# Optimization experiments

Measured on AMD Instinct MI355X. Metric: run time of the kernel, lower is better.

Reference implementation:

```python
"""One inference step (1 trunk layer) of a hybrid decoder: parallel RWKV-7 time-mixing branch and
Conformer convolution branch on a shared RMS-normalised input. Both branches are Mamba-style widened
with SiLU gates, each is projected to D_MODEL, and the two are merged by per-channel sigmoid gates and
one output projection. A Gemma-3n per-layer input embedding is then added, followed by a final RMSNorm.

Inputs:
  x_prompt    (BATCH, SEQ, D_MODEL)           new sequences, positions 0..SEQ-1
  x_sample    (DEC_BATCH, DEC_SEQ, D_MODEL)   new tokens at positions PAST_LEN..PAST_LEN+DEC_SEQ-1
  state_shift (DEPTH, DEC_BATCH, SHIFT_W)     previous token's pre-shift projection row (RWKV columns)
  state_wkv   (DEPTH, DEC_BATCH, H_A, HEAD, HEAD)  RWKV-7 matrix state, [value_dim, key_dim]
  state_conv  (DEPTH, DEC_BATCH, CONV_K-1, D_B)    last CONV_K-1 GLU-output rows (depthwise conv input)
  p_prompt    (DEPTH, BATCH, SEQ, PLE_DIM), p_sample (DEPTH, DEC_BATCH, DEC_SEQ, PLE_DIM)
  followed by the weights (leading DEPTH axis) and final_g (D_MODEL,).
Output tuple:
  (y_prompt (BATCH, SEQ, D_MODEL), y_sample (DEC_BATCH, DEC_SEQ, D_MODEL),
   new_shift_prompt (DEPTH, BATCH, SHIFT_W), new_wkv_prompt (DEPTH, BATCH, H_A, HEAD, HEAD),
   new_conv_prompt (DEPTH, BATCH, CONV_K-1, D_B),
   new_shift_sample (DEPTH, DEC_BATCH, SHIFT_W), new_wkv_sample (DEPTH, DEC_BATCH, H_A, HEAD, HEAD),
   new_conv_sample (DEPTH, DEC_BATCH, CONV_K-1, D_B))
"""
import jax, jax.numpy as jnp
from jax import lax

D_MODEL = 2048
BATCH = 4
SEQ = 2048
DEPTH = 1
DEC_BATCH = 128
DEC_SEQ = 1

D_A = D_MODEL // 2
HEAD = 64
H_A = D_A // HEAD
LORA_W = 64
LORA_A = 64
D_B = D_MODEL // 2
CONV_K = 31
PLE_DIM = 256
SHIFT_W = 3 * D_A + LORA_W + LORA_A
N_IN = SHIFT_W + D_A + 2 * D_B + D_B + 2 * D_MODEL
RMS_EPS = 1e-6
LN_EPS = 1e-5
GN_EPS = 64e-5


def _rmsnorm(x, g):
    xf = x.astype(jnp.float32)
    xf = xf * lax.rsqrt(jnp.mean(xf * xf, axis=-1, keepdims=True) + RMS_EPS)
    return (xf * g.astype(jnp.float32)).astype(x.dtype)


def _wkv7_scan(S0, r, w, k, v, a, b):
    def step(S, inp):
        r_t, w_t, k_t, v_t, a_t, b_t = inp
        sa = jnp.einsum('bhij,bhj->bhi', S, a_t)
        S = S * w_t[:, :, None, :] + sa[..., None] * b_t[:, :, None, :] + v_t[..., None] * k_t[:, :, None, :]
        return S, jnp.einsum('bhij,bhj->bhi', S, r_t)
    seq = tuple(jnp.swapaxes(t.astype(jnp.float32), 0, 1) for t in (r, w, k, v, a, b))
    S, ys = lax.scan(step, S0.astype(jnp.float32), seq)
    return S, jnp.swapaxes(ys, 0, 1)


def _layer(x, p, shift_prev, wkv_prev, conv_prev, norm_g, w_in, shift_mu, w0, w_lora_b, a0, a_lora_b,
           k_k, k_a, r_k, lnx_g, lnx_b, w_proj_a, conv_w, conv_b, cln_g, cln_b, w_proj_b, w_out,
           w_ple, w_ple_gate):
    f32 = jnp.float32
    Bn, T, _ = x.shape
    dt = x.dtype
    xn = _rmsnorm(x, norm_g)
    proj = jnp.einsum('btd,dn->btn', xn, w_in)
    o1 = SHIFT_W
    o2 = o1 + D_A
    o3 = o2 + 2 * D_B
    o4 = o3 + D_B
    p_shift = proj[..., :o1]
    gate_a = proj[..., o1:o2]
    glu_in = proj[..., o2:o3]
    gate_b = proj[..., o3:o4]
    merge = proj[..., o4:]

    prev = jnp.concatenate([shift_prev[:, None].astype(dt), p_shift[:, :-1]], axis=1)
    xs = p_shift + shift_mu * (prev - p_shift)
    new_shift = p_shift[:, -1]
    r = xs[..., :D_A]
    k = xs[..., D_A:2 * D_A]
    v = xs[..., 2 * D_A:3 * D_A]
    xw = xs[..., 3 * D_A:3 * D_A + LORA_W]
    xa = xs[..., 3 * D_A + LORA_W:]
    w_log = -jax.nn.softplus(-(w0 + jnp.tanh(xw) @ w_lora_b).astype(f32)) - 0.5
    decay = jnp.exp(-jnp.exp(w_log))
    a = jax.nn.sigmoid((a0 + xa @ a_lora_b).astype(f32))
    hd = lambda t: t.reshape(Bn, T, H_A, HEAD)
    kk = hd(k.astype(f32) * k_k)
    kk = kk / jnp.maximum(jnp.sqrt(jnp.sum(kk * kk, axis=-1, keepdims=True)), 1e-12)
    kf = hd(k.astype(f32) * (1.0 + (a - 1.0) * k_a))
    rf = hd(r.astype(f32))
    vf = hd(v.astype(f32))
    S, o = _wkv7_scan(wkv_prev, rf, hd(decay), kf, vf, -kk, kk * hd(a))
    mu = jnp.mean(o, axis=-1, keepdims=True)
    var = jnp.mean(jnp.square(o - mu), axis=-1, keepdims=True)
    o = ((o - mu) * lax.rsqrt(var + GN_EPS)).reshape(Bn, T, D_A) * lnx_g + lnx_b
    bonus = jnp.sum(rf * kf * r_k, axis=-1, keepdims=True) * vf
    o = o + bonus.reshape(Bn, T, D_A)
    y_a = jnp.einsum('btc,cd->btd', (o * jax.nn.silu(gate_a.astype(f32))).astype(dt), w_proj_a)

    u = glu_in[..., :D_B] * jax.nn.sigmoid(glu_in[..., D_B:])
    ucat = jnp.concatenate([conv_prev.astype(dt), u], axis=1)
    c = lax.conv_general_dilated(ucat, conv_w[:, None, :].astype(dt), (1,), 'VALID',
                                 dimension_numbers=('NWC', 'WIO', 'NWC'),
                                 feature_group_count=D_B) + conv_b
    new_conv = ucat[:, -(CONV_K - 1):]
    cf = c.astype(f32)
    cm = jnp.mean(cf, axis=-1, keepdims=True)
    cv = jnp.mean(jnp.square(cf - cm), axis=-1, keepdims=True)
    cf = (cf - cm) * lax.rsqrt(cv + LN_EPS) * cln_g + cln_b
    cb = jax.nn.silu(cf) * jax.nn.silu(gate_b.astype(f32))
    y_b = jnp.einsum('btc,cd->btd', cb.astype(dt), w_proj_b)

    ga = merge[..., :D_MODEL]
    gb = merge[..., D_MODEL:]
    m = jax.nn.sigmoid(ga) * y_a + jax.nn.sigmoid(gb) * y_b
    h = x + jnp.einsum('btd,de->bte', m, w_out)
    h = h + jax.nn.sigmoid(jnp.einsum('btd,de->bte', h, w_ple_gate)) * jnp.einsum('btp,pd->btd', p, w_ple)
    return h, new_shift, S.astype(wkv_prev.dtype), new_conv


def setup_inputs(seed: int = 0) -> dict:
    key = jax.random.key(seed)
    ks = jax.random.split(key, 32)
    nrm = lambda k, s, sc: jax.random.normal(k, s, jnp.float32) * sc
    L = DEPTH
    return {
        'x_prompt': nrm(ks[0], (BATCH, SEQ, D_MODEL), 1.0),
        'x_sample': nrm(ks[1], (DEC_BATCH, DEC_SEQ, D_MODEL), 1.0),
        'state_shift': nrm(ks[2], (L, DEC_BATCH, SHIFT_W), 1.0),
        'state_wkv': nrm(ks[3], (L, DEC_BATCH, H_A, HEAD, HEAD), 0.3),
        'state_conv': nrm(ks[4], (L, DEC_BATCH, CONV_K - 1, D_B), 0.5),
        'p_prompt': nrm(ks[5], (L, BATCH, SEQ, PLE_DIM), 1.0),
        'p_sample': nrm(ks[6], (L, DEC_BATCH, DEC_SEQ, PLE_DIM), 1.0),
        'norm_g': 1.0 + nrm(ks[7], (L, D_MODEL), 0.01),
        'w_in': nrm(ks[8], (L, D_MODEL, N_IN), D_MODEL ** -0.5),
        'shift_mu': jax.random.uniform(ks[9], (L, SHIFT_W), jnp.float32),
        'w0': jax.random.uniform(ks[10], (L, D_A), jnp.float32, -6.0, 0.0),
        'w_lora_b': nrm(ks[11], (L, LORA_W, D_A), 0.1 * LORA_W ** -0.5),
        'a0': nrm(ks[12], (L, D_A), 0.1),
        'a_lora_b': nrm(ks[13], (L, LORA_A, D_A), 0.1 * LORA_A ** -0.5),
        'k_k': 0.85 + nrm(ks[14], (L, D_A), 0.02),
        'k_a': 1.0 + nrm(ks[15], (L, D_A), 0.02),
        'r_k': nrm(ks[16], (L, H_A, HEAD), 0.1),
        'lnx_g': 1.0 + nrm(ks[17], (L, D_A), 0.01),
        'lnx_b': nrm(ks[18], (L, D_A), 0.01),
        'w_proj_a': nrm(ks[19], (L, D_A, D_MODEL), D_A ** -0.5),
        'conv_w': nrm(ks[20], (L, CONV_K, D_B), CONV_K ** -0.5),
        'conv_b': nrm(ks[21], (L, D_B), 0.01),
        'cln_g': 1.0 + nrm(ks[22], (L, D_B), 0.01),
        'cln_b': nrm(ks[23], (L, D_B), 0.01),
        'w_proj_b': nrm(ks[24], (L, D_B, D_MODEL), D_B ** -0.5),
        'w_out': nrm(ks[25], (L, D_MODEL, D_MODEL), D_MODEL ** -0.5),
        'w_ple': nrm(ks[26], (L, PLE_DIM, D_MODEL), PLE_DIM ** -0.5),
        'w_ple_gate': nrm(ks[27], (L, D_MODEL, D_MODEL), D_MODEL ** -0.5),
        'final_g': 1.0 + nrm(ks[28], (D_MODEL,), 0.01),
    }


def reference(x_prompt, x_sample, state_shift, state_wkv, state_conv, p_prompt, p_sample,
              norm_g, w_in, shift_mu, w0, w_lora_b, a0, a_lora_b, k_k, k_a, r_k, lnx_g, lnx_b,
              w_proj_a, conv_w, conv_b, cln_g, cln_b, w_proj_b, w_out, w_ple, w_ple_gate, final_g):
    Bp = x_prompt.shape[0]
    hp, hs = x_prompt, x_sample
    ps_shift, ps_wkv, ps_conv = [], [], []
    ss_shift, ss_wkv, ss_conv = [], [], []
    for i in range(DEPTH):
        lw = (norm_g[i], w_in[i], shift_mu[i], w0[i], w_lora_b[i], a0[i], a_lora_b[i], k_k[i], k_a[i],
              r_k[i], lnx_g[i], lnx_b[i], w_proj_a[i], conv_w[i], conv_b[i], cln_g[i], cln_b[i],
              w_proj_b[i], w_out[i], w_ple[i], w_ple_gate[i])
        hp, sh, wk, cv = _layer(hp, p_prompt[i],
                                jnp.zeros((Bp, SHIFT_W), x_prompt.dtype),
                                jnp.zeros((Bp, H_A, HEAD, HEAD), jnp.float32),
                                jnp.zeros((Bp, CONV_K - 1, D_B), x_prompt.dtype), *lw)
        ps_shift.append(sh)
        ps_wkv.append(wk)
        ps_conv.append(cv)
        hs, sh, wk, cv = _layer(hs, p_sample[i], state_shift[i], state_wkv[i], state_conv[i], *lw)
        ss_shift.append(sh)
        ss_wkv.append(wk)
        ss_conv.append(cv)
    y_prompt = _rmsnorm(hp, final_g)
    y_sample = _rmsnorm(hs, final_g)
    return (y_prompt, y_sample, jnp.stack(ps_shift), jnp.stack(ps_wkv), jnp.stack(ps_conv),
            jnp.stack(ss_shift), jnp.stack(ss_wkv), jnp.stack(ss_conv))
```

## Files before the change

### kernel.hip

```cpp
#include <hip/hip_runtime.h>
#include <cstdio>
#include <cstdint>
namespace pg8 {
#define PG8_LAS __attribute__((address_space(3)))
typedef unsigned short bf16_t;
typedef short bf16x8 __attribute__((ext_vector_type(8)));
typedef float f32x4 __attribute__((ext_vector_type(4)));
typedef unsigned u32x4 __attribute__((ext_vector_type(4)));
constexpr int BM = 256, BK = 64, HALF = 128, HTB = HALF * BK * 2  , STAGE_BYTES = 8 * HTB, NXCD = 8, WGM = 8;

__host__ __device__ __forceinline__ int lds_byte(int r, int c) { const int st = (r >> 4) * 2 + (c >> 5), rr = r & 15, cc = c & 31, ob = rr * 64 + cc * 2; return st * 1024 + (ob ^ (((ob >> 9) & 1) << 5)); }
__host__ __device__ __forceinline__ void stage_rc(int b, int& R, int& C) { const int st = b / 1024, sb = b % 1024, swz = sb ^ (((sb >> 9) & 1) << 5); R = (st >> 1) * 16 + swz / 64; C = (st & 1) * 32 + (swz % 64) / 2; }
__host__ __device__ __forceinline__ int perm32(int rho) { const int n = rho >> 4, i = rho & 15; return 8 * (i >> 2) + 4 * n + (i & 3); }

struct Unit { int pm, pn; };
struct Gemm { const bf16_t* A; const bf16_t* Bt; int M, N, K; };

struct StaticOrder {
    int nM, nN, nwg, G, c;
    __host__ __device__ void init(int M, int N, int G_, int c_) { nM = M / BM; nN = N / BM; nwg = nM * nN; G = G_; c = c_; }
    __host__ __device__ bool next(int i, Unit& u) const {
        const long L = (long)i * G + c; if (L >= nwg) return false;
        int wgid = (int)L; { const int q = nwg / NXCD, r = nwg % NXCD, xcd = wgid % NXCD, off = wgid / NXCD; wgid = (xcd < r ? xcd * (q + 1) : r * (q + 1) + (xcd - r) * q) + off; }
        const int nig = WGM * nN, gid = wgid / nig, fm = gid * WGM, gsz = (nM - fm) < WGM ? (nM - fm) : WGM;
        u.pm = fm + ((wgid % nig) % gsz); u.pn = (wgid % nig) / gsz; return true;
    }
    __device__ __forceinline__ void a_ready(const Unit&) const {}
    __device__ __forceinline__ void done(const Unit&) const {}
};


__device__ __forceinline__ unsigned cvt_pk_bf16(float lo, float hi) { unsigned r; asm volatile("v_cvt_pk_bf16_f32 %0, %1, %2" : "=v"(r) : "v"(lo), "v"(hi)); return r; }
__device__ __forceinline__ float bflo(unsigned u) { return __uint_as_float(u << 16); }
__device__ __forceinline__ float bfhi(unsigned u) { return __uint_as_float(u & 0xffff0000u); }
__device__ __forceinline__ float sigm(float x) { return __builtin_amdgcn_rcpf(1.0f + __expf(-x)); }
constexpr int E_MV = 8320;

struct EpiProj {
    static constexpr bool PERM = true, AFTER_DRAIN = false, HAS_MID = false;
    bf16_t *PS, *GA, *GLU, *GB, *MG;
    __device__ __forceinline__ void operator()(const f32x4 (&acc)[2][2][4][2], const Unit& u, int wr, int wc, int fr, int fq) const {
        bf16_t* base; int ldc, ct; const int pn = u.pn;
        if (pn < 13) { base = PS; ldc = 3328; ct = pn; } else if (pn < 17) { base = GA; ldc = 1024; ct = pn - 13; } else if (pn < 25) { base = GLU; ldc = 2048; ct = pn - 17; }
        else if (pn < 29) { base = GB; ldc = 1024; ct = pn - 25; } else { base = MG; ldc = 4096; ct = pn - 29; }
        int row0 = u.pm * BM + wr * 64 + fr; const int col0 = ct * BM + wc * 32 + 8 * fq; const bool glu = pn >= 17 && pn < 25;
        asm volatile("" : "+v"(row0));
#pragma unroll
        for (int ai = 0; ai < 2; ++ai)
#pragma unroll
            for (int m = 0; m < 4; ++m) {
                if (glu) { bf16_t* rowp = GLU + (size_t)(row0 + ai * HALF + m * 16) * 1024 + ct * HALF + wc * 32 + 8 * fq;
                    const f32x4 v0 = acc[ai][0][m][0], v1 = acc[ai][0][m][1], g0 = acc[ai][1][m][0], g1 = acc[ai][1][m][1];
                    u32x4 w; w.x = cvt_pk_bf16(v0[0] * sigm(g0[0]), v0[1] * sigm(g0[1])); w.y = cvt_pk_bf16(v0[2] * sigm(g0[2]), v0[3] * sigm(g0[3]));
                    w.z = cvt_pk_bf16(v1[0] * sigm(g1[0]), v1[1] * sigm(g1[1])); w.w = cvt_pk_bf16(v1[2] * sigm(g1[2]), v1[3] * sigm(g1[3]));
                    *(u32x4*)rowp = w;
                } else { bf16_t* rowp = base + (size_t)(row0 + ai * HALF + m * 16) * ldc + col0;
#pragma unroll
                    for (int bj = 0; bj < 2; ++bj) { const f32x4 v0 = acc[ai][bj][m][0], v1 = acc[ai][bj][m][1];
                        u32x4 w; w.x = cvt_pk_bf16(v0[0], v0[1]); w.y = cvt_pk_bf16(v0[2], v0[3]); w.z = cvt_pk_bf16(v1[0], v1[1]); w.w = cvt_pk_bf16(v1[2], v1[3]);
                        *(u32x4*)(rowp + bj * HALF) = w; } }
                asm volatile("" ::: "memory"); }
    }
};
struct EpiStoreBf16 {
    static constexpr bool PERM = true, AFTER_DRAIN = false, HAS_MID = false;
    bf16_t* O; int ldc;
    __device__ __forceinline__ void operator()(const f32x4 (&acc)[2][2][4][2], const Unit& u, int wr, int wc, int fr, int fq) const {
        const int row0 = u.pm * BM + wr * 64 + fr, col0 = u.pn * BM + wc * 32 + 8 * fq;
#pragma unroll
        for (int ai = 0; ai < 2; ++ai)
#pragma unroll
            for (int m = 0; m < 4; ++m) { bf16_t* rowp = O + (size_t)(row0 + ai * HALF + m * 16) * ldc + col0;
#pragma unroll
                for (int bj = 0; bj < 2; ++bj) { const f32x4 v0 = acc[ai][bj][m][0], v1 = acc[ai][bj][m][1];
                    u32x4 w; w.x = cvt_pk_bf16(v0[0], v0[1]); w.y = cvt_pk_bf16(v0[2], v0[3]); w.z = cvt_pk_bf16(v1[0], v1[1]); w.w = cvt_pk_bf16(v1[2], v1[3]);
                    *(u32x4*)(rowp + bj * HALF) = w; } }
    }
};
struct EpiGate {
    static constexpr bool PERM = true, AFTER_DRAIN = false, HAS_MID = true;
    const bf16_t* MG; bf16_t* Mb;
    __device__ __forceinline__ void mid(f32x4 (&acc)[2][2][4][2], const Unit& u, int wr, int wc, int fr, int fq) const {
        int row0 = u.pm * BM + wr * 64 + fr, col0 = u.pn * BM + wc * 32 + 8 * fq;
        asm volatile("" : "+v"(row0), "+v"(col0));
#pragma unroll
        for (int ai = 0; ai < 2; ++ai)
#pragma unroll
            for (int m = 0; m < 4; ++m) { const size_t row = (size_t)(row0 + ai * HALF + m * 16);
#pragma unroll
                for (int bj = 0; bj < 2; ++bj) { const int col = col0 + bj * HALF;
                    const u32x4 ga = *(const u32x4*)(MG + row * 4096 + col), gb = *(const u32x4*)(MG + row * 4096 + 2048 + col);
#define EG_F(a_, b_) (sigm(a_) * (1.0f + __expf(-(b_))))
                    acc[ai][bj][m][0][0] *= EG_F(bflo(ga.x), bflo(gb.x)); acc[ai][bj][m][0][1] *= EG_F(bfhi(ga.x), bfhi(gb.x)); acc[ai][bj][m][0][2] *= EG_F(bflo(ga.y), bflo(gb.y)); acc[ai][bj][m][0][3] *= EG_F(bfhi(ga.y), bfhi(gb.y));
                    acc[ai][bj][m][1][0] *= EG_F(bflo(ga.z), bflo(gb.z)); acc[ai][bj][m][1][1] *= EG_F(bfhi(ga.z), bfhi(gb.z)); acc[ai][bj][m][1][2] *= EG_F(bflo(ga.w), bflo(gb.w)); acc[ai][bj][m][1][3] *= EG_F(bfhi(ga.w), bfhi(gb.w));
#undef EG_F
                }
                asm volatile("" ::: "memory"); }
    }
    __device__ __forceinline__ void operator()(const f32x4 (&acc)[2][2][4][2], const Unit& u, int wr, int wc, int fr, int fq) const {
        const int row0 = u.pm * BM + wr * 64 + fr, col0 = u.pn * BM + wc * 32 + 8 * fq;
#pragma unroll
        for (int ai = 0; ai < 2; ++ai)
#pragma unroll
            for (int m = 0; m < 4; ++m) { const size_t row = (size_t)(row0 + ai * HALF + m * 16);
#pragma unroll
                for (int bj = 0; bj < 2; ++bj) { const int col = col0 + bj * HALF; const u32x4 g = *(const u32x4*)(MG + row * 4096 + 2048 + col);
                    f32x4 v0 = acc[ai][bj][m][0], v1 = acc[ai][bj][m][1];
                    v0[0] *= sigm(bflo(g.x)); v0[1] *= sigm(bfhi(g.x)); v0[2] *= sigm(bflo(g.y)); v0[3] *= sigm(bfhi(g.y));
                    v1[0] *= sigm(bflo(g.z)); v1[1] *= sigm(bfhi(g.z)); v1[2] *= sigm(bflo(g.w)); v1[3] *= sigm(bfhi(g.w));
                    u32x4 w; w.x = cvt_pk_bf16(v0[0], v0[1]); w.y = cvt_pk_bf16(v0[2], v0[3]); w.z = cvt_pk_bf16(v1[0], v1[1]); w.w = cvt_pk_bf16(v1[2], v1[3]);
                    *(u32x4*)(Mb + row * 2048 + col) = w; }
                asm volatile("" ::: "memory"); }
    }
};
struct EpiRes {
    static constexpr bool PERM = true, AFTER_DRAIN = false, HAS_MID = false;
    const float* xp; const float* xs; bf16_t* HB;
    __device__ __forceinline__ void operator()(const f32x4 (&acc)[2][2][4][2], const Unit& u, int wr, int wc, int fr, int fq) const {
        const int row0 = u.pm * BM + wr * 64 + fr, col0 = u.pn * BM + wc * 32 + 8 * fq;
#pragma unroll
        for (int ai = 0; ai < 2; ++ai)
#pragma unroll
            for (int m = 0; m < 4; ++m) { const int r = row0 + ai * HALF + m * 16; const size_t row = (size_t)r; const bool valid = r < E_MV;
                const float* xr = r < 8192 ? xp + row * 2048 : xs + (size_t)(r - 8192) * 2048;
#pragma unroll
                for (int bj = 0; bj < 2; ++bj) { const int col = col0 + bj * HALF;
                    f32x4 v0 = acc[ai][bj][m][0], v1 = acc[ai][bj][m][1];
                    if (valid) { v0 += *(const f32x4*)(xr + col); v1 += *(const f32x4*)(xr + col + 4); }
                    u32x4 w; w.x = cvt_pk_bf16(v0[0], v0[1]); w.y = cvt_pk_bf16(v0[2], v0[3]); w.z = cvt_pk_bf16(v1[0], v1[1]); w.w = cvt_pk_bf16(v1[2], v1[3]);
                    *(u32x4*)(HB + row * 2048 + col) = w; }
                asm volatile("" ::: "memory"); }
    }
};
struct EpiPle {
    static constexpr bool PERM = true, AFTER_DRAIN = false, HAS_MID = false;
    const bf16_t* HB; const bf16_t* E; bf16_t* H2B;
    __device__ __forceinline__ void operator()(const f32x4 (&acc)[2][2][4][2], const Unit& u, int wr, int wc, int fr, int fq) const {
        const int row0 = u.pm * BM + wr * 64 + fr, col0 = u.pn * BM + wc * 32 + 8 * fq;
#pragma unroll
        for (int ai = 0; ai < 2; ++ai)
#pragma unroll
            for (int m = 0; m < 4; ++m) { const int r = row0 + ai * HALF + m * 16; const size_t row = (size_t)r;
                if (r < E_MV) {
#pragma unroll
                for (int bj = 0; bj < 2; ++bj) { const int col = col0 + bj * HALF; const u32x4 e = *(const u32x4*)(E + row * 2048 + col), h = *(const u32x4*)(HB + row * 2048 + col);
// ... 265 lines not shown
            if (og + 1u == (tg + 1u) * nx) xb_add(&bar[XB_TOPGEN], 1u);
            else XB_SPIN(xb_ld(&bar[XB_TOPGEN]) == tg, bar);
            __builtin_amdgcn_fence(__ATOMIC_ACQUIRE, "agent");
            xb_add(&bar[XB_XGEN(b.x)], 1u);
            asm volatile("s_waitcnt vmcnt(0)" ::: "memory");
        } else {
            XB_SPIN(xb_ld(&bar[XB_XGEN(b.x)]) == gen, bar);
            __builtin_amdgcn_fence(__ATOMIC_ACQUIRE, "agent");
            asm volatile("s_waitcnt vmcnt(0)" ::: "memory");
        }
    }
    __syncthreads();
}

struct Args { const float* in[29]; float* out; unsigned char* ws; int ph_lo, ph_hi, li, pad; };
struct PArgs { LAS unsigned char* lds; };
__device__ __forceinline__ const float* argp(const PArgs& a, int i) {
    const v2u p = *(const LAS v2u*)(a.lds + LDSCTL_OFF + 8 * i);
    const unsigned long long q = ((unsigned long long)(unsigned)__builtin_amdgcn_readfirstlane((int)p.y) << 32) | (unsigned)__builtin_amdgcn_readfirstlane((int)p.x);
    return (const float*)(const GAS float*)q;
}
#define A_IN(i) argp(a, (i))
#define A_OUT ((float*)argp(a, 29))
#define A_WS ((unsigned char*)argp(a, 30))
__device__ __forceinline__ int opaque_tid() { int t = threadIdx.x; asm volatile("" : "+v"(t)); return t; }
enum { I_XP = 0, I_XS, I_SSHIFT, I_SWKV, I_SCONV, I_PP, I_PS, I_NORMG, I_WIN, I_MU, I_W0, I_WLB, I_A0, I_ALB, I_KK, I_KA, I_RK, I_LNXG, I_LNXB, I_WPA, I_CONVW, I_CONVB, I_CLNG, I_CLNB, I_WPB, I_WOUT,
       I_WPLE, I_WPG, I_FING };

__device__ __forceinline__ void p0_transpose_item(const float* W, int K, int N, bf16* WT, int gap_at, LAS float* scr, int item, int lane, int ldk = 0, int koff = 0) {
    if (ldk == 0) ldk = K;
    const int nblk = N / 32, kb = item / nblk, nb = item % nblk, k0 = 64 * kb, n0 = 32 * nb, row_off = (n0 >= gap_at) ? 128 : 0;
    int n0d = n0; if (gap_at == SHW && n0 >= 4224 && n0 < 4224 + 2048) { const int j_ = n0 - 4224, ch_ = j_ & 1023, gt_ = j_ >> 10; n0d = 4224 + (ch_ >> 7) * 256 + gt_ * 128 + (ch_ & 127); }
#pragma unroll
    for (int i = 0; i < 8; ++i) { const int kk = 8 * i + (lane >> 3), n4 = (lane & 7) * 4; const f32x4 v = *(const f32x4*)(W + (size_t)(k0 + kk) * N + n0 + n4);
        LAS float* d = scr + kk * 33 + n4; d[0] = v.x; d[1] = v.y; d[2] = v.z; d[3] = v.w; }
    LDS_WAIT(); asm volatile("" ::: "memory");
    const int c = lane & 7;
#pragma unroll
    for (int j = 0; j < 4; ++j) { const int n = (lane >> 3) + 8 * j; const LAS float* s = scr + (8 * c) * 33 + n;
        v4u o; o.x = pk2(s[0 * 33], s[1 * 33]); o.y = pk2(s[2 * 33], s[3 * 33]); o.z = pk2(s[4 * 33], s[5 * 33]); o.w = pk2(s[6 * 33], s[7 * 33]);
        *(GAS v4u*)(WT + (size_t)(row_off + n0d + n) * ldk + koff + k0 + 8 * c) = o; }
    LDS_WAIT(); asm volatile("" ::: "memory");
}
__device__ __forceinline__ void p0_item_load(f32x4 (&v)[8], const float* W, int N, int item, int lane) {
    const int nblk = N / 32, kb = item / nblk, nb = item % nblk, k0 = 64 * kb, n0 = 32 * nb;
#pragma unroll
    for (int i = 0; i < 8; ++i) { const int kk = 8 * i + (lane >> 3), n4 = (lane & 7) * 4; v[i] = *(const f32x4*)(W + (size_t)(k0 + kk) * N + n0 + n4); }
}
__device__ __forceinline__ void p0_item_store(const f32x4 (&v)[8], int K, int N, bf16* WT, int gap_at, LAS float* scr, int item, int lane) {
    const int nblk = N / 32, kb = item / nblk, nb = item % nblk, k0 = 64 * kb, n0 = 32 * nb, row_off = (n0 >= gap_at) ? 128 : 0;
    int n0d = n0; if (gap_at == SHW && n0 >= 4224 && n0 < 4224 + 2048) { const int j_ = n0 - 4224, ch_ = j_ & 1023, gt_ = j_ >> 10; n0d = 4224 + (ch_ >> 7) * 256 + gt_ * 128 + (ch_ & 127); }
#pragma unroll
    for (int i = 0; i < 8; ++i) { const int kk = 8 * i + (lane >> 3), n4 = (lane & 7) * 4; LAS float* d = scr + kk * 33 + n4; d[0] = v[i].x; d[1] = v[i].y; d[2] = v[i].z; d[3] = v[i].w; }
    LDS_WAIT(); asm volatile("" ::: "memory");
    const int c = lane & 7;
#pragma unroll
    for (int j = 0; j < 4; ++j) { const int n = (lane >> 3) + 8 * j; const LAS float* s_ = scr + (8 * c) * 33 + n;
        v4u o; o.x = pk2(s_[0 * 33], s_[1 * 33]); o.y = pk2(s_[2 * 33], s_[3 * 33]); o.z = pk2(s_[4 * 33], s_[5 * 33]); o.w = pk2(s_[6 * 33], s_[7 * 33]);
        *(GAS v4u*)(WT + (size_t)(row_off + n0d + n) * K + k0 + 8 * c) = o; }
    LDS_WAIT(); asm volatile("" ::: "memory");
}
__device__ __forceinline__ void p0_prologue(const PArgs& a, LAS unsigned char* lds, int lane, int wave, int vcu, int G) {
    unsigned char* ws = A_WS;
    LAS float* scr = (LAS float*)(lds + wave * 16384);
    const int gw = vcu * NWAVES + wave, NGW = G * NWAVES;
    constexpr int NOGAP = 1 << 30;
    constexpr int I_IN = (DM / 64) * (NIN / 32), I_A = (DA / 64) * (DM / 32), I_O = (DM / 64) * (DM / 32), I_P = (PLE / 64) * (DM / 32), I_L = (64 / 64) * (DA / 32);
    constexpr int NITEMS = I_IN + 2 * I_L;
    {
        const float* Win = A_IN(I_WIN); bf16* WtIn = (bf16*)(ws + WS_WTIN);
        f32x4 va[8], vb[8]; int it = gw;
        if (it < I_IN) p0_item_load(va, Win, NIN, it, lane);
        for (; it < I_IN; it += 2 * NGW) {
            if (it + NGW < I_IN) p0_item_load(vb, Win, NIN, it + NGW, lane);
            p0_item_store(va, DM, NIN, WtIn, SHW, scr, it, lane);
            if (it + NGW < I_IN) { if (it + 2 * NGW < I_IN) p0_item_load(va, Win, NIN, it + 2 * NGW, lane); p0_item_store(vb, DM, NIN, WtIn, SHW, scr, it + NGW, lane); }
        }
    }
    for (int it = I_IN + gw; it < NITEMS; it += NGW) {
        int r = it;
        if (r < I_IN) { p0_transpose_item(A_IN(I_WIN), DM, NIN, (bf16*)(ws + WS_WTIN), SHW, scr, r, lane); continue; } r -= I_IN;
        if (r < I_L) { p0_transpose_item(A_IN(I_WLB), 64, DA, (bf16*)(ws + WS_WLT), NOGAP, scr, r, lane); continue; } r -= I_L;
        p0_transpose_item(A_IN(I_ALB), 64, DA, (bf16*)(ws + WS_ALT), NOGAP, scr, r, lane);
    }
    { GAS v4u* z = (GAS v4u*)(ws + WS_WTIN + (size_t)SHW * DM * 2); for (int i = gw * 64 + lane; i < 128 * DM * 2 / 16; i += NGW * 64) z[i] = (v4u){0u, 0u, 0u, 0u}; }
    const float* xp = A_IN(I_XP); const float* xs = A_IN(I_XS); const float* ng = A_IN(I_NORMG);
    bf16* XN = (bf16*)(ws + WS_XN);
    for (int m = gw; m < MPAD; m += NGW) {
        GAS v2u* o8 = (GAS v2u*)(XN + (size_t)m * DM) + lane;
        if (m >= MV) {
#pragma unroll
            for (int j = 0; j < 8; ++j) o8[64 * j] = (v2u){0u, 0u};
            continue; }
        const GAS f32x4* xr = (const GAS f32x4*)(m < MP ? xp + (size_t)m * DM : xs + (size_t)(m - MP) * DM) + lane;
        f32x4 v[8]; float s = 0.f;
#pragma unroll
        for (int j = 0; j < 8; ++j) { v[j] = xr[64 * j]; s += (v[j].x * v[j].x + v[j].y * v[j].y) + (v[j].z * v[j].z + v[j].w * v[j].w); }
        const float rs = 1.0f / sqrtf(wave_sum(s) * (1.0f / DM) + RMS_EPS);
#pragma unroll
        for (int j = 0; j < 8; ++j) { const f32x4 g = ((const GAS f32x4*)ng)[lane + 64 * j]; const f32x4 y = v[j] * rs * g; o8[64 * j] = (v2u){pk2(y.x, y.y), pk2(y.z, y.w)}; }
    }
    const float* pp = A_IN(I_PP); const float* ps = A_IN(I_PS);
    bf16* PB = (bf16*)(ws + WS_PB);
    for (int m = gw; m < MPAD; m += NGW) {
        GAS v2u* o8 = (GAS v2u*)(PB + (size_t)m * PLE) + lane;
        if (m >= MV) { *o8 = (v2u){0u, 0u}; continue; }
        const f32x4 v = ((const GAS f32x4*)(m < MP ? pp + (size_t)m * PLE : ps + (size_t)(m - MP) * PLE))[lane];
        *o8 = (v2u){pk2(v.x, v.y), pk2(v.z, v.w)};
    }
}

__device__ __forceinline__ void late_weights(const PArgs& a, LAS unsigned char* lds, int lane, int wave, int grp, int gwi, int ngw) {
    unsigned char* ws = A_WS;
    LAS float* scr = (LAS float*)(lds + wave * 16384);
    constexpr int NOGAP = 1 << 30;
    constexpr int I_A = (DA / 64) * (DM / 32), I_O = (DM / 64) * (DM / 32), I_P = (PLE / 64) * (DM / 32);
    if (grp == 0) {
        for (int r = gwi; r < 2 * I_A; r += ngw) {
            if (r < I_A) p0_transpose_item(A_IN(I_WPA), DA, DM, (bf16*)(ws + WS_WAT), NOGAP, scr, r, lane, 2 * DA, 0);
            else p0_transpose_item(A_IN(I_WPB), DA, DM, (bf16*)(ws + WS_WAT), NOGAP, scr, r - I_A, lane, 2 * DA, DA); }
    } else {
        for (int r = gwi; r < 2 * I_O + I_P; r += ngw) {
            if (r < I_O) p0_transpose_item(A_IN(I_WOUT), DM, DM, (bf16*)(ws + WS_WOT), NOGAP, scr, r, lane);
            else if (r < 2 * I_O) p0_transpose_item(A_IN(I_WPG), DM, DM, (bf16*)(ws + WS_WGT), NOGAP, scr, r - I_O, lane);
            else p0_transpose_item(A_IN(I_WPLE), PLE, DM, (bf16*)(ws + WS_WPT), NOGAP, scr, r - 2 * I_O, lane); }
    }
}

struct PrepC { float mur, muk, muv, w0, a0, kk, ka, rk; };
__device__ __forceinline__ void prep_phase(const PArgs& a, LAS unsigned char* lds, int tid, int lane, int wave) {
// ... 873 lines not shown
struct EpiPleNorm {
    static constexpr bool PERM = true, AFTER_DRAIN = true, HAS_MID = false;
    const bf16_t* HB; const bf16_t* E; float* rowsq; const float* fg; float* out; XcdBarrier bar;
    __device__ __forceinline__ void fused(f32x4 (&acc)[2][2][4][2], const Unit& u, int wr, int wc, int, int, LAS unsigned char* lds, int, int) const {
        int t = threadIdx.x; asm volatile("" : "+v"(t)); const int lane = t & 63, fr = lane & 15, fq = lane >> 4;
        int row0 = u.pm * BM + wr * 64 + fr; const int col0 = u.pn * BM + wc * 32 + 8 * fq;
        asm volatile("" : "+v"(row0));
        LAS float* rs_l = (LAS float*)lds;
#pragma unroll
        for (int ai = 0; ai < 2; ++ai)
#pragma unroll
            for (int m = 0; m < 4; ++m) { const size_t row = (size_t)(row0 + ai * HALF + m * 16); float ss = 0.f;
#pragma unroll
                for (int bj = 0; bj < 2; ++bj) { const int col = col0 + bj * HALF; const u32x4 e = *(const u32x4*)(E + row * 2048 + col), h = *(const u32x4*)(HB + row * 2048 + col);
                    const f32x4 v0 = acc[ai][bj][m][0], v1 = acc[ai][bj][m][1];
                    f32x4 h0, h1;
                    h0[0] = bflo(h.x) + sigm(v0[0]) * bflo(e.x); h0[1] = bfhi(h.x) + sigm(v0[1]) * bfhi(e.x); h0[2] = bflo(h.y) + sigm(v0[2]) * bflo(e.y); h0[3] = bfhi(h.y) + sigm(v0[3]) * bfhi(e.y);
                    h1[0] = bflo(h.z) + sigm(v1[0]) * bflo(e.z); h1[1] = bfhi(h.z) + sigm(v1[1]) * bfhi(e.z); h1[2] = bflo(h.w) + sigm(v1[2]) * bflo(e.w); h1[3] = bfhi(h.w) + sigm(v1[3]) * bfhi(e.w);
                    acc[ai][bj][m][0] = h0; acc[ai][bj][m][1] = h1;
                    ss += ((h0[0] * h0[0] + h0[1] * h0[1]) + (h0[2] * h0[2] + h0[3] * h0[3])) + ((h1[0] * h1[0] + h1[1] * h1[1]) + (h1[2] * h1[2] + h1[3] * h1[3])); }
                ss += __shfl_xor(ss, 16); ss += __shfl_xor(ss, 32);
                if (fq == 0) rs_l[wc * 256 + wr * 64 + ai * HALF + m * 16 + fr] = ss;
                asm volatile("" ::: "memory"); }
        LDS_WAIT(); __syncthreads();
        if (t < 256) (void)__hip_atomic_fetch_add(rowsq + u.pm * BM + t, (rs_l[t] + rs_l[256 + t]) + (rs_l[512 + t] + rs_l[768 + t]), __ATOMIC_RELAXED, __HIP_MEMORY_SCOPE_AGENT);
        xcd_barrier(bar);
#pragma unroll
        for (int ai = 0; ai < 2; ++ai)
#pragma unroll
            for (int m = 0; m < 4; ++m) { const size_t row = (size_t)(row0 + ai * HALF + m * 16);
                const float rs = __builtin_amdgcn_rsqf(rowsq[row] * (1.0f / 2048.0f) + 1e-6f);
#pragma unroll
                for (int bj = 0; bj < 2; ++bj) { const int col = col0 + bj * HALF; const f32x4 g0 = *(const f32x4*)(fg + col), g1 = *(const f32x4*)(fg + col + 4);
                    *(f32x4*)(out + row * 2048 + col) = acc[ai][bj][m][0] * rs * g0; *(f32x4*)(out + row * 2048 + col + 4) = acc[ai][bj][m][1] * rs * g1; }
                asm volatile("" ::: "memory"); }
    }
};
}

__global__ void __launch_bounds__(NTHR, 2) hybrid_fwd(Args args) {
    extern __shared__ __attribute__((aligned(16))) unsigned char lds_raw[];
    LAS unsigned char* lds = (LAS unsigned char*)lds_raw;
    volatile LAS unsigned* MISC = (volatile LAS unsigned*)(lds + MISC_OFF);
    const int G = gridDim.x; const int bx = blockIdx.x; const int vcu = (G % 8 == 0) ? (bx % 8) * (G / 8) + bx / 8 : bx;
    {
        const int tid0 = opaque_tid();
        for (int u = tid0; u < (LDS_BYTES - LDSCTL_OFF) / 4; u += NTHR) ((LAS unsigned*)(lds + LDSCTL_OFF))[u] = 0u;
        __syncthreads();
        if (tid0 < 31) { const unsigned long long p = tid0 < 29 ? (unsigned long long)args.in[tid0] : (tid0 == 29 ? (unsigned long long)args.out : (unsigned long long)args.ws);
            *(LAS v2u*)(lds + LDSCTL_OFF + 8 * tid0) = (v2u){(unsigned)p, (unsigned)(p >> 32)}; }
        LDS_WAIT(); __syncthreads();
    }
    const PArgs a{lds};
    XcdBarrier bar; bar.bar = nullptr; bar.x = 0; bar.st = nullptr;
    if (N_LAUNCHES != PER_PHASE) bar = xcd_barrier_post((unsigned*)(A_WS + WS_CTL) + CW_BAR + args.li * XCD_BAR_WORDS, MISC + 8);
    const int lo = args.ph_lo, hi = args.ph_hi;
#define IN(k) (lo <= (k) && (k) < hi)
#define SEAM(k) do { if (IN(k) && IN((k) + 1)) xcd_barrier(bar); } while (0)
    using namespace pg8;
    if (IN(0)) { const int t = opaque_tid(); p0_prologue(a, lds, t & 63, __builtin_amdgcn_readfirstlane(t >> 6), vcu, G); SEAM(0); }
    if (IN(1)) {
        unsigned char* ws = A_WS;
        Gemm g{(const bf16_t*)(ws + WS_XN), (const bf16_t*)(ws + WS_WTIN), MPAD, N1, DM}; StaticOrder S; S.init(MPAD, N1, G, bx);
        EpiProj E{(bf16_t*)(ws + WS_PS), (bf16_t*)(ws + WS_GA), (bf16_t*)(ws + WS_GLU), (bf16_t*)(ws + WS_GB), (bf16_t*)(ws + WS_MG)};
        gemm_phase<EpiProj, StaticOrder, true, true>(lds, g, S, E);
        {
            const int nun = (MPAD / 256) * (N1 / 256), full = nun % G;
            if (full != 0 && bx >= full) { __syncthreads(); const int t = opaque_tid(); late_weights(a, lds, t & 63, __builtin_amdgcn_readfirstlane(t >> 6), 0, (bx - full) * NWAVES + (t >> 6), (G - full) * NWAVES);
                if (LATE_IN_P1) late_weights(a, lds, t & 63, __builtin_amdgcn_readfirstlane(t >> 6), 1, (bx - full) * NWAVES + (t >> 6), (G - full) * NWAVES); }
            else if (full == 0) { __syncthreads(); const int t = opaque_tid(); late_weights(a, lds, t & 63, __builtin_amdgcn_readfirstlane(t >> 6), 0, bx * NWAVES + (t >> 6), G * NWAVES); }
        }
        SEAM(1);
    }
    if (IN(3)) { const int t = opaque_tid(); p3_phase(a, lds, t, t & 63, __builtin_amdgcn_readfirstlane(t >> 6), args.li); SEAM(3); }
    if (IN(4)) { const int t = opaque_tid(); p4_phase(a, lds, t, t & 63, __builtin_amdgcn_readfirstlane(t >> 6), args.li); SEAM(4); }
    if (IN(5)) { const int t = opaque_tid(); p5_phase(a, t, t & 63, __builtin_amdgcn_readfirstlane(t >> 6)); SEAM(5); }
    if (IN(6)) {
        unsigned char* ws = A_WS;
        StaticOrder S; S.init(MP, DM, G, bx);
        { Gemm g{(const bf16_t*)(ws + WS_OA), (const bf16_t*)(ws + WS_WAT), MP, DM, 2 * DA}; EpiGate E{(const bf16_t*)(ws + WS_MG), (bf16_t*)(ws + WS_MB)};
          gemm_phase<EpiGate, StaticOrder, true, true>(lds, g, S, E); }
        __syncthreads();
        { const int t = opaque_tid(); thin_g2(a, lds, t & 63, __builtin_amdgcn_readfirstlane(t >> 6)); }
        SEAM(6);
    }
    if (IN(7)) {
        unsigned char* ws = A_WS;
        { StaticOrder S; S.init(MP, DM, G, bx); Gemm g{(const bf16_t*)(ws + WS_MB), (const bf16_t*)(ws + WS_WOT), MP, DM, DM};
          EpiRes E{A_IN(I_XP), A_IN(I_XS), (bf16_t*)(ws + WS_HB)};
          gemm_phase<EpiRes, StaticOrder, true, true>(lds, g, S, E); }
        __syncthreads();
        { StaticOrder S; S.init(MP, DM, G, G - 1 - bx); Gemm g{(const bf16_t*)(ws + WS_PB), (const bf16_t*)(ws + WS_WPT), MP, DM, PLE};
          EpiStoreBf16 E{(bf16_t*)(ws + WS_E), DM};
          gemm_phase<EpiStoreBf16, StaticOrder, true, true>(lds, g, S, E); }
        __syncthreads();
        { const int t = opaque_tid(); thin_g3(a, lds, t & 63, __builtin_amdgcn_readfirstlane(t >> 6)); }
        SEAM(7);
    }
    if (IN(8)) {
        unsigned char* ws = A_WS;
        StaticOrder S; S.init(MP, DM, G, bx); Gemm g{(const bf16_t*)(ws + WS_HB), (const bf16_t*)(ws + WS_WGT), MP, DM, DM};
        if (FUSE_NORM && G == 256 && IN(9)) {
            { const int t = opaque_tid(); thin_g4(a, lds, t & 63, __builtin_amdgcn_readfirstlane(t >> 6)); }
            __syncthreads();
            EpiPleNorm E{(const bf16_t*)(ws + WS_HB), (const bf16_t*)(ws + WS_E), (float*)(ws + WS_CTL) + CW_ROWSQ, A_IN(I_FING), A_OUT, bar};
            gemm_phase<EpiPleNorm, StaticOrder, true, true>(lds, g, S, E);
            { const int t = opaque_tid(); final_norm(a, t & 63, __builtin_amdgcn_readfirstlane(t >> 6), vcu, G, MP); }
        } else {
            EpiPle E{(const bf16_t*)(ws + WS_HB), (const bf16_t*)(ws + WS_E), (bf16_t*)(ws + WS_H2B)};
            gemm_phase<EpiPle, StaticOrder, true, true>(lds, g, S, E);
            __syncthreads();
            { const int t = opaque_tid(); thin_g4(a, lds, t & 63, __builtin_amdgcn_readfirstlane(t >> 6)); }
            SEAM(8);
        }
    }
    if (IN(9) && !(FUSE_NORM && G == 256 && IN(8))) { const int t = opaque_tid(); final_norm(a, t & 63, __builtin_amdgcn_readfirstlane(t >> 6), vcu, G); }
#undef IN
#undef SEAM
}

extern "C" void kernel_launch(void* const* d_in, const int* in_sizes, int n_in, void* d_out, int out_size, void* d_ws, size_t ws_size, hipStream_t stream) {
    static int grid = 0;
    if (grid == 0) {
        if (n_in != 29 || out_size != (int)O_END || ws_size < WS_END) { fprintf(stderr, "kernel_launch: built for 29 inputs, %zu outputs, >= %zu bytes of workspace; got n_in %d, out %d, ws %zu; nothing launched\n", (size_t)O_END, (size_t)WS_END, n_in, out_size, ws_size); grid = -1; return; }
        int dev = 0, cus = 0, per_cu = 0;
        if (hipGetDevice(&dev) != hipSuccess || hipDeviceGetAttribute(&cus, hipDeviceAttributeMultiprocessorCount, dev) != hipSuccess) { fprintf(stderr, "kernel_launch: device query failed\n"); grid = -1; return; }
        if (hipFuncSetAttribute((const void*)hybrid_fwd, hipFuncAttributeMaxDynamicSharedMemorySize, LDS_BYTES) != hipSuccess) { fprintf(stderr, "kernel_launch: hipFuncSetAttribute failed\n"); grid = -1; return; }
        if (hipOccupancyMaxActiveBlocksPerMultiprocessor(&per_cu, (const void*)hybrid_fwd, NTHR, LDS_BYTES) != hipSuccess || per_cu < 1)
            fprintf(stderr, "kernel_launch: note: occupancy query reports %d workgroups per CU\n", per_cu);
        (void)hipGetLastError();
        grid = cus;
    }
    if (grid < 0) return;
    if (hipMemsetAsync((char*)d_ws + WS_CTL, 0, CTL_ZERO_BYTES, stream) != hipSuccess) { fprintf(stderr, "kernel_launch: hipMemsetAsync failed\n"); return; }
// ... 13 lines not shown
```

Before: 863.0 us.

## Prefetch gate loads in epilogues, use nontemporal memory ops, narrow tile grouping

The gate epilogues now double-buffer their global gate loads one row-group ahead so the sigmoid math overlaps memory latency. The weight-transpose prologue drops its manual load/store software pipeline in favour of the simple per-item path with nontemporal loads. RMSNorm input reads and final output stores also become nontemporal. Three GEMM phases switch to a group size of 4 in their tile order. These are several unrelated tweaks, so any effect on cache locality or register pressure is mixed.

After: 831.6 us (median of 2 runs). 3.6% less time.

```diff
diff --git a/kernel.hip b/kernel.hip
--- a/kernel.hip
+++ b/kernel.hip
@@ -17,12 +17,12 @@
 struct Gemm { const bf16_t* A; const bf16_t* Bt; int M, N, K; };
 
 struct StaticOrder {
-    int nM, nN, nwg, G, c;
+    int nM, nN, nwg, G, c, wgm = WGM;
     __host__ __device__ void init(int M, int N, int G_, int c_) { nM = M / BM; nN = N / BM; nwg = nM * nN; G = G_; c = c_; }
     __host__ __device__ bool next(int i, Unit& u) const {
         const long L = (long)i * G + c; if (L >= nwg) return false;
         int wgid = (int)L; { const int q = nwg / NXCD, r = nwg % NXCD, xcd = wgid % NXCD, off = wgid / NXCD; wgid = (xcd < r ? xcd * (q + 1) : r * (q + 1) + (xcd - r) * q) + off; }
-        const int nig = WGM * nN, gid = wgid / nig, fm = gid * WGM, gsz = (nM - fm) < WGM ? (nM - fm) : WGM;
+        const int nig = wgm * nN, gid = wgid / nig, fm = gid * wgm, gsz = (nM - fm) < wgm ? (nM - fm) : wgm;
         u.pm = fm + ((wgid % nig) % gsz); u.pn = (wgid % nig) / gsz; return true;
     }
     __device__ __forceinline__ void a_ready(const Unit&) const {}
@@ -83,34 +83,42 @@
     __device__ __forceinline__ void mid(f32x4 (&acc)[2][2][4][2], const Unit& u, int wr, int wc, int fr, int fq) const {
         int row0 = u.pm * BM + wr * 64 + fr, col0 = u.pn * BM + wc * 32 + 8 * fq;
         asm volatile("" : "+v"(row0), "+v"(col0));
-#pragma unroll
-        for (int ai = 0; ai < 2; ++ai)
-#pragma unroll
-            for (int m = 0; m < 4; ++m) { const size_t row = (size_t)(row0 + ai * HALF + m * 16);
-#pragma unroll
-                for (int bj = 0; bj < 2; ++bj) { const int col = col0 + bj * HALF;
-                    const u32x4 ga = *(const u32x4*)(MG + row * 4096 + col), gb = *(const u32x4*)(MG + row * 4096 + 2048 + col);
+        u32x4 ga[2][2], gb[2][2];
+#define EG_LOAD(g_) do { const size_t o_ = (size_t)(row0 + ((g_) >> 2) * HALF + ((g_) & 3) * 16) * 4096 + col0; \
+            ga[(g_) & 1][0] = *(const u32x4*)(MG + o_); ga[(g_) & 1][1] = *(const u32x4*)(MG + o_ + HALF); gb[(g_) & 1][0] = *(const u32x4*)(MG + o_ + 2048); gb[(g_) & 1][1] = *(const u32x4*)(MG + o_ + 2048 + HALF); } while (0)
 #define EG_F(a_, b_) (sigm(a_) * (1.0f + __expf(-(b_))))
-                    acc[ai][bj][m][0][0] *= EG_F(bflo(ga.x), bflo(gb.x)); acc[ai][bj][m][0][1] *= EG_F(bfhi(ga.x), bfhi(gb.x)); acc[ai][bj][m][0][2] *= EG_F(bflo(ga.y), bflo(gb.y)); acc[ai][bj][m][0][3] *= EG_F(bfhi(ga.y), bfhi(gb.y));
-                    acc[ai][bj][m][1][0] *= EG_F(bflo(ga.z), bflo(gb.z)); acc[ai][bj][m][1][1] *= EG_F(bfhi(ga.z), bfhi(gb.z)); acc[ai][bj][m][1][2] *= EG_F(bflo(ga.w), bflo(gb.w)); acc[ai][bj][m][1][3] *= EG_F(bfhi(ga.w), bfhi(gb.w));
+        EG_LOAD(0);
+#pragma unroll
+        for (int g = 0; g < 8; ++g) { const int ai = g >> 2, m = g & 3;
+            if (g + 1 < 8) EG_LOAD(g + 1);
+            asm volatile("" ::: "memory");
+#pragma unroll
+            for (int bj = 0; bj < 2; ++bj) { const u32x4 a_ = ga[g & 1][bj], b_ = gb[g & 1][bj];
+                acc[ai][bj][m][0][0] *= EG_F(bflo(a_.x), bflo(b_.x)); acc[ai][bj][m][0][1] *= EG_F(bfhi(a_.x), bfhi(b_.x)); acc[ai][bj][m][0][2] *= EG_F(bflo(a_.y), bflo(b_.y)); acc[ai][bj][m][0][3] *= EG_F(bfhi(a_.y), bfhi(b_.y));
+                acc[ai][bj][m][1][0] *= EG_F(bflo(a_.z), bflo(b_.z)); acc[ai][bj][m][1][1] *= EG_F(bfhi(a_.z), bfhi(b_.z)); acc[ai][bj][m][1][2] *= EG_F(bflo(a_.w), bflo(b_.w)); acc[ai][bj][m][1][3] *= EG_F(bfhi(a_.w), bfhi(b_.w)); }
+        }
 #undef EG_F
-                }
-                asm volatile("" ::: "memory"); }
+#undef EG_LOAD
     }
     __device__ __forceinline__ void operator()(const f32x4 (&acc)[2][2][4][2], const Unit& u, int wr, int wc, int fr, int fq) const {
-        const int row0 = u.pm * BM + wr * 64 + fr, col0 = u.pn * BM + wc * 32 + 8 * fq;
-#pragma unroll
-        for (int ai = 0; ai < 2; ++ai)
-#pragma unroll
-            for (int m = 0; m < 4; ++m) { const size_t row = (size_t)(row0 + ai * HALF + m * 16);
-#pragma unroll
-                for (int bj = 0; bj < 2; ++bj) { const int col = col0 + bj * HALF; const u32x4 g = *(const u32x4*)(MG + row * 4096 + 2048 + col);
-                    f32x4 v0 = acc[ai][bj][m][0], v1 = acc[ai][bj][m][1];
-                    v0[0] *= sigm(bflo(g.x)); v0[1] *= sigm(bfhi(g.x)); v0[2] *= sigm(bflo(g.y)); v0[3] *= sigm(bfhi(g.y));
-                    v1[0] *= sigm(bflo(g.z)); v1[1] *= sigm(bfhi(g.z)); v1[2] *= sigm(bflo(g.w)); v1[3] *= sigm(bfhi(g.w));
-                    u32x4 w; w.x = cvt_pk_bf16(v0[0], v0[1]); w.y = cvt_pk_bf16(v0[2], v0[3]); w.z = cvt_pk_bf16(v1[0], v1[1]); w.w = cvt_pk_bf16(v1[2], v1[3]);
-                    *(u32x4*)(Mb + row * 2048 + col) = w; }
-                asm volatile("" ::: "memory"); }
+        int row0 = u.pm * BM + wr * 64 + fr; const int col0 = u.pn * BM + wc * 32 + 8 * fq;
+        asm volatile("" : "+v"(row0));
+        u32x4 gq[2][2];
+#define EG_LOAD(g_) do { const size_t o_ = (size_t)(row0 + ((g_) >> 2) * HALF + ((g_) & 3) * 16) * 4096 + 2048 + col0; gq[(g_) & 1][0] = *(const u32x4*)(MG + o_); gq[(g_) & 1][1] = *(const u32x4*)(MG + o_ + HALF); } while (0)
+        EG_LOAD(0);
+#pragma unroll
+        for (int gi = 0; gi < 8; ++gi) { const int ai = gi >> 2, m = gi & 3; const size_t row = (size_t)(row0 + ai * HALF + m * 16);
+            if (gi + 1 < 8) EG_LOAD(gi + 1);
+            asm volatile("" ::: "memory");
+#pragma unroll
+            for (int bj = 0; bj < 2; ++bj) { const int col = col0 + bj * HALF; const u32x4 g = gq[gi & 1][bj];
+                f32x4 v0 = acc[ai][bj][m][0], v1 = acc[ai][bj][m][1];
+                v0[0] *= sigm(bflo(g.x)); v0[1] *= sigm(bfhi(g.x)); v0[2] *= sigm(bflo(g.y)); v0[3] *= sigm(bfhi(g.y));
+                v1[0] *= sigm(bflo(g.z)); v1[1] *= sigm(bfhi(g.z)); v1[2] *= sigm(bflo(g.w)); v1[3] *= sigm(bfhi(g.w));
+                u32x4 w; w.x = cvt_pk_bf16(v0[0], v0[1]); w.y = cvt_pk_bf16(v0[2], v0[3]); w.z = cvt_pk_bf16(v1[0], v1[1]); w.w = cvt_pk_bf16(v1[2], v1[3]);
+                *(u32x4*)(Mb + row * 2048 + col) = w; }
+        }
+#undef EG_LOAD
     }
 };
 struct EpiRes {
@@ -442,7 +450,7 @@
     const int nblk = N / 32, kb = item / nblk, nb = item % nblk, k0 = 64 * kb, n0 = 32 * nb, row_off = (n0 >= gap_at) ? 128 : 0;
     int n0d = n0; if (gap_at == SHW && n0 >= 4224 && n0 < 4224 + 2048) { const int j_ = n0 - 4224, ch_ = j_ & 1023, gt_ = j_ >> 10; n0d = 4224 + (ch_ >> 7) * 256 + gt_ * 128 + (ch_ & 127); }
 #pragma unroll
-    for (int i = 0; i < 8; ++i) { const int kk = 8 * i + (lane >> 3), n4 = (lane & 7) * 4; const f32x4 v = *(const f32x4*)(W + (size_t)(k0 + kk) * N + n0 + n4);
+    for (int i = 0; i < 8; ++i) { const int kk = 8 * i + (lane >> 3), n4 = (lane & 7) * 4; const f32x4 v = __builtin_nontemporal_load((const f32x4*)(W + (size_t)(k0 + kk) * N + n0 + n4));
         LAS float* d = scr + kk * 33 + n4; d[0] = v.x; d[1] = v.y; d[2] = v.z; d[3] = v.w; }
     LDS_WAIT(); asm volatile("" ::: "memory");
     const int c = lane & 7;
@@ -450,24 +458,6 @@
     for (int j = 0; j < 4; ++j) { const int n = (lane >> 3) + 8 * j; const LAS float* s = scr + (8 * c) * 33 + n;
         v4u o; o.x = pk2(s[0 * 33], s[1 * 33]); o.y = pk2(s[2 * 33], s[3 * 33]); o.z = pk2(s[4 * 33], s[5 * 33]); o.w = pk2(s[6 * 33], s[7 * 33]);
         *(GAS v4u*)(WT + (size_t)(row_off + n0d + n) * ldk + koff + k0 + 8 * c) = o; }
-    LDS_WAIT(); asm volatile("" ::: "memory");
-}
-__device__ __forceinline__ void p0_item_load(f32x4 (&v)[8], const float* W, int N, int item, int lane) {
-    const int nblk = N / 32, kb = item / nblk, nb = item % nblk, k0 = 64 * kb, n0 = 32 * nb;
-#pragma unroll
-    for (int i = 0; i < 8; ++i) { const int kk = 8 * i + (lane >> 3), n4 = (lane & 7) * 4; v[i] = *(const f32x4*)(W + (size_t)(k0 + kk) * N + n0 + n4); }
-}
-__device__ __forceinline__ void p0_item_store(const f32x4 (&v)[8], int K, int N, bf16* WT, int gap_at, LAS float* scr, int item, int lane) {
-    const int nblk = N / 32, kb = item / nblk, nb = item % nblk, k0 = 64 * kb, n0 = 32 * nb, row_off = (n0 >= gap_at) ? 128 : 0;
-    int n0d = n0; if (gap_at == SHW && n0 >= 4224 && n0 < 4224 + 2048) { const int j_ = n0 - 4224, ch_ = j_ & 1023, gt_ = j_ >> 10; n0d = 4224 + (ch_ >> 7) * 256 + gt_ * 128 + (ch_ & 127); }
-#pragma unroll
-    for (int i = 0; i < 8; ++i) { const int kk = 8 * i + (lane >> 3), n4 = (lane & 7) * 4; LAS float* d = scr + kk * 33 + n4; d[0] = v[i].x; d[1] = v[i].y; d[2] = v[i].z; d[3] = v[i].w; }
-    LDS_WAIT(); asm volatile("" ::: "memory");
-    const int c = lane & 7;
-#pragma unroll
-    for (int j = 0; j < 4; ++j) { const int n = (lane >> 3) + 8 * j; const LAS float* s_ = scr + (8 * c) * 33 + n;
-        v4u o; o.x = pk2(s_[0 * 33], s_[1 * 33]); o.y = pk2(s_[2 * 33], s_[3 * 33]); o.z = pk2(s_[4 * 33], s_[5 * 33]); o.w = pk2(s_[6 * 33], s_[7 * 33]);
-        *(GAS v4u*)(WT + (size_t)(row_off + n0d + n) * K + k0 + 8 * c) = o; }
     LDS_WAIT(); asm volatile("" ::: "memory");
 }
 __device__ __forceinline__ void p0_prologue(const PArgs& a, LAS unsigned char* lds, int lane, int wave, int vcu, int G) {
@@ -477,17 +467,7 @@
     constexpr int NOGAP = 1 << 30;
     constexpr int I_IN = (DM / 64) * (NIN / 32), I_A = (DA / 64) * (DM / 32), I_O = (DM / 64) * (DM / 32), I_P = (PLE / 64) * (DM / 32), I_L = (64 / 64) * (DA / 32);
     constexpr int NITEMS = I_IN + 2 * I_L;
-    {
-        const float* Win = A_IN(I_WIN); bf16* WtIn = (bf16*)(ws + WS_WTIN);
-        f32x4 va[8], vb[8]; int it = gw;
-        if (it < I_IN) p0_item_load(va, Win, NIN, it, lane);
-        for (; it < I_IN; it += 2 * NGW) {
-            if (it + NGW < I_IN) p0_item_load(vb, Win, NIN, it + NGW, lane);
-            p0_item_store(va, DM, NIN, WtIn, SHW, scr, it, lane);
-            if (it + NGW < I_IN) { if (it + 2 * NGW < I_IN) p0_item_load(va, Win, NIN, it + 2 * NGW, lane); p0_item_store(vb, DM, NIN, WtIn, SHW, scr, it + NGW, lane); }
-        }
-    }
-    for (int it = I_IN + gw; it < NITEMS; it += NGW) {
+    for (int it = gw; it < NITEMS; it += NGW) {
         int r = it;
         if (r < I_IN) { p0_transpose_item(A_IN(I_WIN), DM, NIN, (bf16*)(ws + WS_WTIN), SHW, scr, r, lane); continue; } r -= I_IN;
         if (r < I_L) { p0_transpose_item(A_IN(I_WLB), 64, DA, (bf16*)(ws + WS_WLT), NOGAP, scr, r, lane); continue; } r -= I_L;
@@ -505,7 +485,7 @@
         const GAS f32x4* xr = (const GAS f32x4*)(m < MP ? xp + (size_t)m * DM : xs + (size_t)(m - MP) * DM) + lane;
         f32x4 v[8]; float s = 0.f;
 #pragma unroll
-        for (int j = 0; j < 8; ++j) { v[j] = xr[64 * j]; s += (v[j].x * v[j].x + v[j].y * v[j].y) + (v[j].z * v[j].z + v[j].w * v[j].w); }
+        for (int j = 0; j < 8; ++j) { v[j] = __builtin_nontemporal_load(&xr[64 * j]); s += (v[j].x * v[j].x + v[j].y * v[j].y) + (v[j].z * v[j].z + v[j].w * v[j].w); }
         const float rs = 1.0f / sqrtf(wave_sum(s) * (1.0f / DM) + RMS_EPS);
 #pragma unroll
         for (int j = 0; j < 8; ++j) { const f32x4 g = ((const GAS f32x4*)ng)[lane + 64 * j]; const f32x4 y = v[j] * rs * g; o8[64 * j] = (v2u){pk2(y.x, y.y), pk2(y.z, y.w)}; }
@@ -1445,7 +1425,7 @@
                 const float rs = __builtin_amdgcn_rsqf(rowsq[row] * (1.0f / 2048.0f) + 1e-6f);
 #pragma unroll
                 for (int bj = 0; bj < 2; ++bj) { const int col = col0 + bj * HALF; const f32x4 g0 = *(const f32x4*)(fg + col), g1 = *(const f32x4*)(fg + col + 4);
-                    *(f32x4*)(out + row * 2048 + col) = acc[ai][bj][m][0] * rs * g0; *(f32x4*)(out + row * 2048 + col + 4) = acc[ai][bj][m][1] * rs * g1; }
+                    __builtin_nontemporal_store(acc[ai][bj][m][0] * rs * g0, (f32x4*)(out + row * 2048 + col)); __builtin_nontemporal_store(acc[ai][bj][m][1] * rs * g1, (f32x4*)(out + row * 2048 + col + 4)); }
                 asm volatile("" ::: "memory"); }
     }
 };
@@ -1490,7 +1470,7 @@
     if (IN(5)) { const int t = opaque_tid(); p5_phase(a, t, t & 63, __builtin_amdgcn_readfirstlane(t >> 6)); SEAM(5); }
     if (IN(6)) {
         unsigned char* ws = A_WS;
-        StaticOrder S; S.init(MP, DM, G, bx);
+        StaticOrder S; S.init(MP, DM, G, bx); S.wgm = 4;
         { Gemm g{(const bf16_t*)(ws + WS_OA), (const bf16_t*)(ws + WS_WAT), MP, DM, 2 * DA}; EpiGate E{(const bf16_t*)(ws + WS_MG), (bf16_t*)(ws + WS_MB)};
           gemm_phase<EpiGate, StaticOrder, true, true>(lds, g, S, E); }
         __syncthreads();
@@ -1499,7 +1479,7 @@
     }
     if (IN(7)) {
         unsigned char* ws = A_WS;
-        { StaticOrder S; S.init(MP, DM, G, bx); Gemm g{(const bf16_t*)(ws + WS_MB), (const bf16_t*)(ws + WS_WOT), MP, DM, DM};
+        { StaticOrder S; S.init(MP, DM, G, bx); S.wgm = 4; Gemm g{(const bf16_t*)(ws + WS_MB), (const bf16_t*)(ws + WS_WOT), MP, DM, DM};
           EpiRes E{A_IN(I_XP), A_IN(I_XS), (bf16_t*)(ws + WS_HB)};
           gemm_phase<EpiRes, StaticOrder, true, true>(lds, g, S, E); }
         __syncthreads();
@@ -1512,7 +1492,7 @@
     }
     if (IN(8)) {
         unsigned char* ws = A_WS;
-        StaticOrder S; S.init(MP, DM, G, bx); Gemm g{(const bf16_t*)(ws + WS_HB), (const bf16_t*)(ws + WS_WGT), MP, DM, DM};
+        StaticOrder S; S.init(MP, DM, G, bx); S.wgm = 4; Gemm g{(const bf16_t*)(ws + WS_HB), (const bf16_t*)(ws + WS_WGT), MP, DM, DM};
         if (FUSE_NORM && G == 256 && IN(9)) {
             { const int t = opaque_tid(); thin_g4(a, lds, t & 63, __builtin_amdgcn_readfirstlane(t >> 6)); }
             __syncthreads();
```
